# Kernel tuning notes

Measured on AMD Instinct MI355X. Metric: run time of the kernel, lower is better.

The kernel has to match this reference:

```python
import jax, jax.numpy as jnp
from jax import lax
import numpy as np

D_MODEL = 1024
BATCH = 16
SEQ = 2048
DEPTH = 1
DEC_BATCH = 32
DEC_SEQ = 4
PAST_LEN = 16384
PAGE_SIZE = 128

R_HEAD_DIM = 64
R_WIDTH = D_MODEL // 2
R_HEADS = R_WIDTH // R_HEAD_DIM
DECAY_LORA = 64
AAA_LORA = 64
R_SHIFT_WIDTH = 3 * R_WIDTH + DECAY_LORA + AAA_LORA
N_HEAD_DIM = 64
N_WIDTH = D_MODEL - R_WIDTH
N_HEADS = N_WIDTH // N_HEAD_DIM
N_KV_HEADS = 2
N_GROUP = N_HEADS // N_KV_HEADS
N_BRANCH = 3
KV_SLOTS = 2 * N_BRANCH
CMP_BLOCK = 32
CMP_STRIDE = 16
SEL_BLOCK = 64
SEL_TOPK = 16
WINDOW = 512
SEL_QUERY_BLOCK = 32
WIN_QUERY_BLOCK = 128
MIX_WIDTH = R_WIDTH + N_WIDTH
PROJ_SPLITS = (R_SHIFT_WIDTH, R_WIDTH, N_WIDTH, N_WIDTH, KV_SLOTS * N_KV_HEADS * N_HEAD_DIM, N_BRANCH * N_HEADS)
PROJ_WIDTH = sum(PROJ_SPLITS)
RMS_EPS = 1e-6
GN_EPS = 64e-5
MASK_NEG = -1e30
SEL_BIAS = 1e4
ATTN_SCALE = N_HEAD_DIM ** -0.5


def rms_norm(x, g):
    xf = x.astype(jnp.float32)
    y = xf * lax.rsqrt(jnp.mean(xf * xf, axis=-1, keepdims=True) + RMS_EPS)
    return (y * g.astype(jnp.float32)).astype(x.dtype)


def masked_softmax(s, mask):
    s = jnp.where(mask, s.astype(jnp.float32), MASK_NEG)
    p = jax.nn.softmax(s, axis=-1)
    return jnp.where(mask, p, 0.0)


def split_proj(p):
    offs = np.cumsum((0,) + PROJ_SPLITS)
    return tuple(p[..., int(offs[i]):int(offs[i + 1])] for i in range(len(PROJ_SPLITS)))


def to_heads(q):
    B, T, _ = q.shape
    return q.reshape(B, T, N_KV_HEADS, N_GROUP, N_HEAD_DIM).transpose(0, 2, 3, 1, 4)


def rwkv_mix(z, z_prev, s0, gate, mu_shift, w0, w_decay_up, a0, w_aaa_up, k_k, k_a, r_k, gn_w, gn_b):
    B, T, _ = z.shape
    f32 = jnp.float32
    zp = jnp.concatenate([z_prev[:, None].astype(z.dtype), z[:, :-1]], axis=1)
    zs = z + (zp - z) * mu_shift
    r, k, v, wd, ad = jnp.split(zs, [R_WIDTH, 2 * R_WIDTH, 3 * R_WIDTH, 3 * R_WIDTH + DECAY_LORA], axis=-1)
    w_log = -jax.nn.softplus(-(w0 + jnp.tanh(wd) @ w_decay_up).astype(f32)) - 0.5
    decay = jnp.exp(-jnp.exp(w_log))
    a = jax.nn.sigmoid((a0 + ad @ w_aaa_up).astype(f32))
    hs = (B, T, R_HEADS, R_HEAD_DIM)
    r, k, v, decay, a = (t.astype(f32).reshape(hs) for t in (r, k, v, decay, a))
    hshape = (R_HEADS, R_HEAD_DIM)
    kk = k * k_k.astype(f32).reshape(hshape)
    kk = kk * lax.rsqrt(jnp.maximum(jnp.sum(kk * kk, axis=-1, keepdims=True), 1e-24))
    k = k * (1.0 + (a - 1.0) * k_a.astype(f32).reshape(hshape))

    def step(S, inp):
        r_t, w_t, k_t, v_t, kk_t, a_t = inp
        sa = jnp.einsum('bhij,bhj->bhi', S, kk_t)
        S = (S * w_t[:, :, None, :] - sa[..., None] * (kk_t * a_t)[:, :, None, :]
             + v_t[..., None] * k_t[:, :, None, :])
        return S, jnp.einsum('bhij,bhj->bhi', S, r_t)

    s_fin, y = lax.scan(step, s0.astype(f32), tuple(jnp.moveaxis(t, 1, 0) for t in (r, decay, k, v, kk, a)))
    y = jnp.moveaxis(y, 0, 1)
    yc = y - jnp.mean(y, axis=-1, keepdims=True)
    y = yc * lax.rsqrt(jnp.mean(yc * yc, axis=-1, keepdims=True) + GN_EPS)
    y = y * gn_w.astype(f32).reshape(hshape) + gn_b.astype(f32).reshape(hshape)
    y = y + jnp.sum(r * k * r_k.astype(f32).reshape(hshape), axis=-1, keepdims=True) * v
    out = y.reshape(B, T, R_WIDTH).astype(z.dtype) * jax.nn.silu(gate)
    return out, s_fin, z[:, -1]


def compress(kv, w_pos, w_mix):
    B, L = kv.shape[:2]
    n_sub = CMP_BLOCK // CMP_STRIDE
    n_chunk = L // CMP_STRIDE
    n_cmp = n_chunk - n_sub + 1
    c = kv[:, :n_chunk * CMP_STRIDE].reshape(B, n_chunk, CMP_STRIDE, 2, N_KV_HEADS, N_HEAD_DIM)
    wp = w_pos.reshape(2, n_sub, CMP_STRIDE, N_HEAD_DIM)
    pooled = jnp.einsum('bjpekd,epd->bjekd', c[:, 0:n_cmp], wp[:, 0])
    for m in range(1, n_sub):
        pooled = pooled + jnp.einsum('bjpekd,epd->bjekd', c[:, m:m + n_cmp], wp[:, m])
    return jnp.einsum('bjekd,edf->bjekf', pooled, w_mix)


def compressed_attn(q, kc, qpos):
    n_cmp = kc.shape[1]
    kend = jnp.arange(n_cmp) * CMP_STRIDE + (CMP_BLOCK - 1)
    mask = kend[None, :] <= qpos[:, None]
    s = jnp.einsum('bkgtd,bjkd->bkgtj', q, kc[:, :, 0]) * ATTN_SCALE
    p = masked_softmax(s, mask)
    o = jnp.einsum('bkgtj,bjkd->bkgtd', p.astype(q.dtype), kc[:, :, 1])
    return o, jnp.sum(p, axis=2)


def select_blocks(imp, qpos, total_len):
    n_cmp = imp.shape[-1]
    n_sel = -(-total_len // SEL_BLOCK)
    cs = jnp.arange(n_cmp) * CMP_STRIDE
    ss = jnp.arange(n_sel) * SEL_BLOCK
    overlap = ((cs[:, None] < ss[None, :] + SEL_BLOCK) & (cs[:, None] + CMP_BLOCK > ss[None, :])).astype(jnp.float32)
    score = jnp.einsum('bktj,js->bkts', imp, overlap)
    cur = (qpos // SEL_BLOCK)[:, None]
    sid = jnp.arange(n_sel)[None, :]
    valid = sid <= cur
    forced = (sid == 0) | (sid == cur) | (sid == cur - 1)
    score = jnp.where(valid, score + jnp.where(forced, SEL_BIAS, 0.0), -SEL_BIAS)
    vals, idx = lax.top_k(score, min(SEL_TOPK, n_sel))
    return idx, vals > -0.5 * SEL_BIAS


def selected_attn(q, ks, vs, idx, valid, qpos):
    B, KV, T, K = idx.shape
    kpos = idx[..., None] * SEL_BLOCK + jnp.arange(SEL_BLOCK)
    mask = (valid[..., None] & (kpos <= qpos[:, None, None])).reshape(B, KV, 1, T, K * SEL_BLOCK)
    ks = ks.reshape(B, KV, T, K * SEL_BLOCK, N_HEAD_DIM)
    vs = vs.reshape(B, KV, T, K * SEL_BLOCK, N_HEAD_DIM)
    s = jnp.einsum('bkgtd,bktnd->bkgtn', q, ks) * ATTN_SCALE
    p = masked_softmax(s, mask)
    return jnp.einsum('bkgtn,bktnd->bkgtd', p.astype(q.dtype), vs)


def selected_prompt_attn(q, kv_sel, idx, valid, qpos):
    B, T = kv_sel.shape[:2]
    n_sel = T // SEL_BLOCK
    blocks = kv_sel.reshape(B, n_sel, SEL_BLOCK, 2, N_KV_HEADS, N_HEAD_DIM).transpose(0, 4, 1, 2, 3, 5)
    bk, bv = blocks[..., 0, :], blocks[..., 1, :]
    bi = jnp.arange(B)[:, None, None, None]
    gi = jnp.arange(N_KV_HEADS)[None, :, None, None]
    nq = T // SEL_QUERY_BLOCK

    def split(t, ax):
        return jnp.moveaxis(t.reshape(t.shape[:ax] + (nq, SEL_QUERY_BLOCK) + t.shape[ax + 1:]), ax, 0)

    def chunk(args):
        qc, ic, vc, pc = args
        return selected_attn(qc, bk[bi, gi, ic], bv[bi, gi, ic], ic, vc, pc)

    out = lax.map(chunk, (split(q, 3), split(idx, 2), split(valid, 2), qpos.reshape(nq, SEL_QUERY_BLOCK)))
    return jnp.moveaxis(out, 0, 3).reshape(B, N_KV_HEADS, N_GROUP, T, N_HEAD_DIM)


def selected_sample_attn(q, kv_new, cache, page_table, idx, valid, qpos):
    B, T = kv_new.shape[:2]
    bpp = PAGE_SIZE // SEL_BLOCK
    n_past = page_table.shape[1] * bpp
    pool = cache.reshape(cache.shape[0] * bpp, SEL_BLOCK, cache.shape[2], N_KV_HEADS, N_HEAD_DIM)
    n_tail = -(-T // SEL_BLOCK)
    tail = jnp.pad(kv_new, ((0, 0), (0, n_tail * SEL_BLOCK - T), (0, 0), (0, 0), (0, 0)))
    tail = tail.reshape(B, n_tail, SEL_BLOCK, 2, N_KV_HEADS, N_HEAD_DIM).transpose(0, 4, 1, 2, 3, 5)
    bi = jnp.arange(B)[:, None, None, None]
    gi = jnp.arange(N_KV_HEADS)[None, :, None, None]
    ip = jnp.minimum(idx, n_past - 1)
    phys = page_table[bi, ip // bpp] * bpp + ip % bpp
    past_rows = pool[phys, :, 2:4, gi]
    tail_rows = tail[bi, gi, jnp.clip(idx - n_past, 0, n_tail - 1)]
    rows = jnp.where((idx < n_past)[..., None, None, None], past_rows.astype(tail_rows.dtype), tail_rows)
    return selected_attn(q, rows[..., 0, :], rows[..., 1, :], idx, valid, qpos)


def window_attn(q, kw, qpos, kpos):
    mask = (kpos[None, :] <= qpos[:, None]) & (kpos[None, :] > qpos[:, None] - WINDOW) & (kpos[None, :] >= 0)
    s = jnp.einsum('bkgtd,bskd->bkgts', q, kw[:, :, 0]) * ATTN_SCALE
    p = masked_softmax(s, mask)
    return jnp.einsum('bkgts,bskd->bkgtd', p.astype(q.dtype), kw[:, :, 1])


def window_prompt_attn(q, kv_win):
    B, T = kv_win.shape[:2]
    padded = jnp.pad(kv_win, ((0, 0), (WINDOW, 0), (0, 0), (0, 0), (0, 0)))
    nq = T // WIN_QUERY_BLOCK

    def chunk(i):
        start = i * WIN_QUERY_BLOCK
        kw = lax.dynamic_slice_in_dim(padded, start, WINDOW + WIN_QUERY_BLOCK, axis=1)
        qc = lax.dynamic_slice_in_dim(q, start, WIN_QUERY_BLOCK, axis=3)
        qpos = start + jnp.arange(WIN_QUERY_BLOCK)
        kpos = start - WINDOW + jnp.arange(WINDOW + WIN_QUERY_BLOCK)
        return window_attn(qc, kw, qpos, kpos)

    out = lax.map(chunk, jnp.arange(nq))
    return jnp.moveaxis(out, 0, 3).reshape(B, N_KV_HEADS, N_GROUP, T, N_HEAD_DIM)


def mixer_out(y_r, o_c, o_s, o_w, gl, gate_n, w_out):
    B, T, _ = y_r.shape
    g = jax.nn.sigmoid(gl.astype(jnp.float32)).reshape(B, T, N_BRANCH, N_KV_HEADS, N_GROUP)
    g = g.transpose(2, 0, 3, 4, 1)[..., None]
    o = g[0] * o_c + g[1] * o_s + g[2] * o_w
    o = o.transpose(0, 3, 1, 2, 4).reshape(B, T, N_WIDTH).astype(y_r.dtype) * jax.nn.silu(gate_n)
    return jnp.concatenate([y_r, o], axis=-1) @ w_out


def prompt_layer(x, norm_g, w_in, mu_shift, w0, w_decay_up, a0, w_aaa_up, k_k, k_a, r_k, gn_w, gn_b,
                 w_cmp_pos, w_cmp_mix, w_out):
    B, T, _ = x.shape
    zr, gate_r, q, gate_n, kv, gl = split_proj(rms_norm(x, norm_g) @ w_in)
    y_r, wkv, shift = rwkv_mix(zr, jnp.zeros((B, R_SHIFT_WIDTH), zr.dtype),
                               jnp.zeros((B, R_HEADS, R_HEAD_DIM, R_HEAD_DIM), jnp.float32), gate_r,
                               mu_shift, w0, w_decay_up, a0, w_aaa_up, k_k, k_a, r_k, gn_w, gn_b)
    kv = kv.reshape(B, T, KV_SLOTS, N_KV_HEADS, N_HEAD_DIM)
    qh = to_heads(q)
    qpos = jnp.arange(T)
    o_c, imp = compressed_attn(qh, compress(kv[:, :, 0:2], w_cmp_pos, w_cmp_mix), qpos)
    idx, valid = select_blocks(imp, qpos, T)
    o_s = selected_prompt_attn(qh, kv[:, :, 2:4], idx, valid, qpos)
# ... rest of the reference not shown
```

## Files before the change

kernel.hip:

```cpp
#include <hip/hip_runtime.h>
#include <cstdint>
#include <cstdio>
#include <cmath>

#ifndef DUPMASK
#define DUPMASK 0
#endif
#ifndef MK_N_LAUNCHES
#define MK_N_LAUNCHES 1
#endif

constexpr int DM = 1024, BATCH = 16, SEQ = 2048, DECB = 32, DECT = 4, PAST = 16384;
constexpr int MP = BATCH * SEQ;
constexpr int MS = DECB * DECT;
constexpr int MTOT = MP + MS;
constexpr int MPAD = 33024;
constexpr int NPROJ = 3992, NP = 4096;
constexpr int ZW = 1664;
constexpr int C_R = 0, C_K = 512, C_V = 1024, C_WD = 1536, C_AD = 1600, C_GL = 1664, C_GR = 1792, C_Q = 2304, C_GN = 2816, C_KV = 3328;
constexpr float QSCALE = 0.125f * 1.4426950408889634f;
constexpr size_t O_YP = 0;
constexpr size_t O_YS = O_YP + (size_t)MP * DM;
constexpr size_t O_KVP = O_YS + (size_t)MS * DM;
constexpr size_t O_KVS = O_KVP + (size_t)MP * 512;
// ... 86 lines not shown
    int nM, nN, nwg, G, c;
    __host__ __device__ void init(int M, int N, int G_, int c_) { nM = M / BM; nN = N / BM; nwg = nM * nN; G = G_; c = c_; }
    __host__ __device__ bool next(int i, Unit& u) const {
        const long L = (long)i * G + c; if (L >= nwg) return false;
        int wgid = (int)L; { const int q = nwg / NXCD, r = nwg % NXCD, xcd = wgid % NXCD, off = wgid / NXCD; wgid = (xcd < r ? xcd * (q + 1) : r * (q + 1) + (xcd - r) * q) + off; }
        const int nig = WGM * nN, gid = wgid / nig, fm = gid * WGM, gsz = (nM - fm) < WGM ? (nM - fm) : WGM;
        u.pm = fm + ((wgid % nig) % gsz); u.pn = (wgid % nig) / gsz; return true;
    }
    __device__ __forceinline__ void a_ready(const Unit&) const {}
    __device__ __forceinline__ void done(const Unit&) const {}
};

struct EpiIn {
    static constexpr bool PERM = true, AFTER_DRAIN = false;
    bf16_t* PJ; const float* RS; float* out;
    __device__ __forceinline__ void operator()(const f32x4 (&acc)[2][2][4][2], const Unit& u, int wr, int wc, int fr, int fq) const {
        const int pn = u.pn;
        const float qs = (pn == 9 || pn == 10) ? QSCALE : 1.0f;
#pragma unroll
        for (int ai = 0; ai < 2; ++ai)
#pragma unroll
            for (int m = 0; m < 4; ++m) {
                const int row = u.pm * BM + ai * HALF + wr * 64 + m * 16 + fr;
                const float rs = RS[row];
                const float rq = rs * qs;
#pragma unroll
                for (int bj = 0; bj < 2; ++bj) {
                    const int col0 = pn * BM + bj * HALF + wc * 32 + 8 * fq;
                    const f32x4 a0 = acc[ai][bj][m][0], a1 = acc[ai][bj][m][1];
                    u32x4 w; w.x = cvtpk(a0[0] * rq, a0[1] * rq); w.y = cvtpk(a0[2] * rq, a0[3] * rq); w.z = cvtpk(a1[0] * rq, a1[1] * rq); w.w = cvtpk(a1[2] * rq, a1[3] * rq);
                    if (!(pn == 13)) *(u32x4*)(PJ + (size_t)row * NP + col0) = w;
                    if (row < MTOT) {
                        if (pn >= 13) {
                            const f32x4 v0 = a0 * rs, v1 = a1 * rs;
                            const int c = col0 - C_KV;
                            if (c < 512) { float* o = out + O_KVP + (size_t)row * 512 + c; *(f32x4*)o = v0; *(f32x4*)(o + 4) = v1; }
                            else {
                                const int cw = c - 512;
                                if (row < MP) { const int t = row & 2047, b = row >> 11; if (t >= 1536) { float* o = out + O_WINP + ((size_t)b * 512 + (t - 1536)) * 256 + cw; *(f32x4*)o = v0; *(f32x4*)(o + 4) = v1; } }
                                else { const int r2 = row - MP, t = r2 & 3, b = r2 >> 2; float* o = out + O_WINS + ((size_t)b * 512 + 508 + t) * 256 + cw; *(f32x4*)o = v0; *(f32x4*)(o + 4) = v1; }
                            }
                        } else if (pn <= 6 && col0 < ZW) {
                            if (row < MP) { if ((row & 2047) == 2047) { float* o = out + O_SHP + (size_t)(row >> 11) * ZW + col0; *(f32x4*)o = a0 * rs; *(f32x4*)(o + 4) = a1 * rs; } }
                            else { const int r2 = row - MP; if ((r2 & 3) == 3) { float* o = out + O_SHS + (size_t)(r2 >> 2) * ZW + col0; *(f32x4*)o = a0 * rs; *(f32x4*)(o + 4) = a1 * rs; } }
                        }
                    }
                }
            }
    }
};
struct EpiOut {
    static constexpr bool PERM = true, AFTER_DRAIN = false;
    const bf16_t* xb; bf16_t* yb;
    __device__ __forceinline__ void operator()(const f32x4 (&acc)[2][2][4][2], const Unit& u, int wr, int wc, int fr, int fq) const {
#pragma unroll
        for (int ai = 0; ai < 2; ++ai)
#pragma unroll
            for (int m = 0; m < 4; ++m) {
                const int row = u.pm * BM + ai * HALF + wr * 64 + m * 16 + fr;
                const bf16_t* xr = xb + (size_t)row * DM;
#pragma unroll
                for (int bj = 0; bj < 2; ++bj) {
                    const int col0 = u.pn * BM + bj * HALF + wc * 32 + 8 * fq;
                    const u32x4 xw = *(const u32x4*)(xr + col0);
                    const f32x4 x0 = (f32x4){bflo(xw.x), bfhi(xw.x), bflo(xw.y), bfhi(xw.y)} + acc[ai][bj][m][0], x1 = (f32x4){bflo(xw.z), bfhi(xw.z), bflo(xw.w), bfhi(xw.w)} + acc[ai][bj][m][1];
                    u32x4 w; w.x = cvtpk(x0[0], x0[1]); w.y = cvtpk(x0[2], x0[3]); w.z = cvtpk(x1[0], x1[1]); w.w = cvtpk(x1[2], x1[3]);
                    *(u32x4*)(yb + (size_t)row * DM + col0) = w;
                }
            }
    }
};
template <class Epi, class Sched, bool ALIGN_EPI = false, bool SP2 = false>
__device__ __forceinline__ void gemm_phase(PG8_LAS unsigned char* lds, const Gemm g, const Sched& S, const Epi& E) {
    const int tid = threadIdx.x, wid = __builtin_amdgcn_readfirstlane(tid >> 6), lane = tid & 63, wr = wid >> 2, wc = wid & 3, fr = lane & 15, fq = lane >> 4;
    const int K = g.K, nt = K / BK;
    unsigned voffA[2], voffB[2];
#pragma unroll
    for (int i = 0; i < 2; ++i) { int R, C; stage_rc(tid * 16 + i * 8192, R, C); const int Rb = Epi::PERM ? ((R & ~31) + perm32(R & 31)) : R;
        voffA[i] = (unsigned)(R * K + C) * 2u; voffB[i] = (unsigned)(Rb * K + C) * 2u; }
    const size_t kstep = (size_t)(BK * 2);
    const size_t hstep = (size_t)HALF * K * 2;
    const size_t tstep = 2 * hstep;
    const unsigned ldsw = (unsigned)wid * 1024u;
    const int aoff = lds_byte(wr * 64 + fr, fq * 8), boff = lds_byte(wc * 32 + fr, fq * 8);
#define PG8_SA(b, h) (((b) * 2 + (h)) * HTB)
#define PG8_SB(b, h) ((4 + (b) * 2 + (h)) * HTB)
#define PG8_STAGE(bufoff, gbase, voff) do { _Pragma("unroll") for (int _i = 0; _i < 2; ++_i) \
        __builtin_amdgcn_global_load_lds((const unsigned*)((const char*)(gbase) + (voff)[_i]), (PG8_LAS unsigned*)(lds + (bufoff) + ldsw + _i * 8192), 16, 0, 0); } while (0)
// ... 216 lines not shown
    if (n < 3328) return 2688 + (n - 2816);
    return 3200 + (n - 3328);
}
__device__ __forceinline__ void transpose_item(const float* W, int ldw, const float* gscale, bool permute, bf16_t* WT, int K, LAS float* scr, int item, int nblk, int lane) {
    const int kb = item / nblk, nb = item % nblk, k0 = 64 * kb, n0 = 32 * nb;
    const int n = n0 + (lane & 31); const int oc = permute ? orig_col(n) : n;
#pragma unroll 8
    for (int i = 0; i < 32; ++i) {
        const int kk = 2 * i + (lane >> 5); float v = 0.f;
        if (oc >= 0) { v = W[(size_t)(k0 + kk) * ldw + oc]; if (gscale) v *= gscale[k0 + kk]; }
        scr[kk * 33 + (lane & 31)] = v;
    }
    asm volatile("s_waitcnt lgkmcnt(0)" ::: "memory");
    const int c = lane & 7;
#pragma unroll
    for (int j = 0; j < 4; ++j) {
        const int nn = (lane >> 3) + 8 * j; const LAS float* s = scr + (8 * c) * 33 + nn;
        u32x4 o; o.x = cvtpk(s[0 * 33], s[1 * 33]); o.y = cvtpk(s[2 * 33], s[3 * 33]); o.z = cvtpk(s[4 * 33], s[5 * 33]); o.w = cvtpk(s[6 * 33], s[7 * 33]);
        *(u32x4*)(WT + (size_t)(n0 + nn) * K + k0 + 8 * c) = o;
    }
    asm volatile("s_waitcnt lgkmcnt(0)" ::: "memory");
}

struct RowsPrompt { const float* kvp; __device__ __forceinline__ const float* operator()(int b, int pos) const { return kvp + ((size_t)(b * 2048 + pos)) * 512; } };
struct RowsSample { const float* cache; const int* pt; __device__ __forceinline__ const float* operator()(int b, int pos) const { const int pg = pt[b * 128 + (pos >> 7)]; return cache + ((size_t)pg * 128 + (pos & 127)) * 512; } };

constexpr int CMP_WP = 0, CMP_WT = 16384, CMP_X = 34816, CMP_PA = 53248, CMP_PB = 87040, CMP_END = 120832, CMP_LD = 72;
__device__ __forceinline__ void load_cmp_consts(const Ctx& C, LAS unsigned char* lds) {
    LAS float* wp = (LAS float*)(lds + CMP_WP); LAS bf16_t* wt = (LAS bf16_t*)(lds + CMP_WT);
    for (int i = C.tid; i < 2 * 32 * 64; i += 512) wp[i] = C.wpos[i];
    for (int i = C.tid; i < 2 * 64 * 64; i += 512) { const int e = i >> 12, d = (i >> 6) & 63, f = i & 63; wt[(e * 64 + f) * CMP_LD + d] = f2bf(C.wmix[i]); }
    LDS_BAR();
}
struct CmpW { f32x4 w1[16], w2[16]; };
__device__ __forceinline__ void load_cmp_w(const Ctx& C, CmpW& W) {
    const int e4 = C.lane >> 5, d0 = (4 * C.lane) & 63;
#pragma unroll
    for (int p = 0; p < 16; ++p) { W.w1[p] = *(const f32x4*)(C.wpos + (e4 * 32 + p) * 64 + d0); W.w2[p] = *(const f32x4*)(C.wpos + (e4 * 32 + 16 + p) * 64 + d0); }
}
template <class Rows>
__device__ __forceinline__ void compress_item(const Rows& R, int b, int j0, int nj, LAS unsigned char* lds, bf16_t* outK, bf16_t* outV, int jpitch, int tid, int lane, int wid, const CmpW& W) {
    LAS float* PA = (LAS float*)(lds + CMP_PA); LAS float* PB = (LAS float*)(lds + CMP_PB);
    for (int cl = wid; cl <= nj; cl += 8) {
        const float* base = R(b, 16 * (j0 + cl)) + 4 * lane;
        f32x4 v[16];
#pragma unroll
        for (int p = 0; p < 16; ++p) v[p] = __builtin_nontemporal_load((const f32x4*)(base + (size_t)p * 512));
        f32x4 a = (f32x4){0.f, 0.f, 0.f, 0.f}, bb = a;
#pragma unroll
        for (int p = 0; p < 16; ++p) { a += v[p] * W.w1[p]; bb += v[p] * W.w2[p]; }
        *(LAS f32x4*)(PA + cl * 256 + 4 * lane) = a; *(LAS f32x4*)(PB + cl * 256 + 4 * lane) = bb;
    }
    LDS_BAR();
    {
        LAS bf16_t* X = (LAS bf16_t*)(lds + CMP_X);
#pragma unroll
        for (int k = 0; k < 4; ++k) {
            const int i = tid + 512 * k, jj = i >> 6, c4 = i & 63, col = 4 * c4, e = col >> 7, kvh = (col >> 6) & 1, d = col & 63;
            f32x4 p = (f32x4){0.f, 0.f, 0.f, 0.f};
            if (jj < nj) p = *(const LAS f32x4*)(PA + jj * 256 + col) + *(const LAS f32x4*)(PB + (jj + 1) * 256 + col);
            u32x2 w; w.x = cvtpk(p.x, p.y); w.y = cvtpk(p.z, p.w);
            *(LAS u32x2*)(X + (e * 64 + 2 * jj + kvh) * CMP_LD + d) = w;
        }
    }
    LDS_BAR();
    {
        const int r32 = lane & 31, hi = lane >> 5, e = wid >> 2, tm = (wid >> 1) & 1, tn = wid & 1;
        const LAS char* A = (const LAS char*)(lds + CMP_X) + e * 64 * CMP_LD * 2; const LAS char* Bt = (const LAS char*)(lds + CMP_WT) + e * 64 * CMP_LD * 2;
        f32x16 acc = (f32x16){};
#pragma unroll
        for (int ks = 0; ks < 4; ++ks) {
            const bf16x8 af = *(const LAS bf16x8*)(A + ((32 * tm + r32) * CMP_LD + 16 * ks + 8 * hi) * 2), bf = *(const LAS bf16x8*)(Bt + ((32 * tn + r32) * CMP_LD + 16 * ks + 8 * hi) * 2);
            acc = __builtin_amdgcn_mfma_f32_32x32x16_bf16(af, bf, acc, 0, 0, 0);
        }
// ... 20 lines not shown
        const int which = i >> 15, r = i & 32767, n = r >> 6, c = r & 63;
        const float v = (which ? C.wau : C.wdu)[c * 512 + n];
        (which ? C.WauT : C.WduT)[n * 64 + c] = f2bf(v);
    }
    for (int m4 = C.gw * 4; m4 < MTOT; m4 += C.NGW * 4) {
        f32x4 v[4][4]; float ss[4];
#pragma unroll
        for (int q = 0; q < 4; ++q) {
            const int m = m4 + q;
            const float* xr = m < MP ? C.xp + (size_t)m * DM : C.xs + (size_t)(m - MP) * DM;
#pragma unroll
            for (int j = 0; j < 4; ++j) v[q][j] = *(const f32x4*)(xr + 4 * (C.lane + 64 * j));
        }
#pragma unroll
        for (int q = 0; q < 4; ++q) {
            float a = 0.f;
#pragma unroll
            for (int j = 0; j < 4; ++j) a += (v[q][j].x * v[q][j].x + v[q][j].y * v[q][j].y) + (v[q][j].z * v[q][j].z + v[q][j].w * v[q][j].w);
            ss[q] = wave_sum_dpp(a);
        }
#pragma unroll
        for (int q = 0; q < 4; ++q) {
            const int m = m4 + q;
            if (C.lane == 0) C.RS[m] = 1.0f / sqrtf(ss[q] * (1.0f / DM) + 1e-6f);
#pragma unroll
            for (int j = 0; j < 4; ++j) { u32x2 o; o.x = cvtpk(v[q][j].x, v[q][j].y); o.y = cvtpk(v[q][j].z, v[q][j].w); *(u32x2*)(C.XB + (size_t)m * DM + 4 * (C.lane + 64 * j)) = o; }
        }
    }
    for (int i = C.bid * 512 + C.tid; i < DECB * 508 * 64; i += C.G * 512) {
        const int b = i / (508 * 64), rem = i % (508 * 64), r = rem >> 6, c4 = rem & 63;
        *(f32x4*)(C.out + O_WINS + ((size_t)b * 512 + r) * 256 + c4 * 4) = *(const f32x4*)(C.win + ((size_t)b * 512 + r + 4) * 256 + c4 * 4);
    }
}

__device__ __forceinline__ float zshift(const Ctx& C, int m, int col) {
    const float z = bf2f(C.PJ[(size_t)m * NP + col]);
    float zp;
    if (m < MP) { zp = (m & 2047) ? bf2f(C.PJ[(size_t)(m - 1) * NP + col]) : 0.f; }
    else { const int r = m - MP; zp = (r & 3) ? bf2f(C.PJ[(size_t)(m - 1) * NP + col]) : C.sshift[(size_t)(r >> 2) * ZW + col]; }
    return z + (zp - z) * C.mu[col];
}
__device__ __forceinline__ void p2_compress_prompt(const Ctx& C, LAS unsigned char* lds, int first, int stride) {
    __syncthreads();
    load_cmp_consts(C, lds);
    CmpW W; load_cmp_w(C, W);
    RowsPrompt R{C.out + O_KVP};
    for (int it = first; it < BATCH * 16; it += stride) {
        const int b = it >> 4, j0 = (it & 15) * 8; const int nj = (127 - j0) < 8 ? (127 - j0) : 8;
        compress_item(R, b, j0, nj, lds, C.CMPK_P, C.CMPV_P, 128, C.tid, C.lane, C.wid, W);
// ... 660 lines not shown
            pw3 = (u32x4){cvtpk(c1[8], c1[9]), cvtpk(c1[10], c1[11]), cvtpk(c1[12], c1[13]), cvtpk(c1[14], c1[15])};
            SB(); MF_L(pw2); MF_O(0, pw2, 2); MF_O(1, pw2, 6); MF_L(pw3); MF_O(0, pw3, 3); MF_O(1, pw3, 7);
#undef SB
#undef MF_L
#undef MF_O
            slot = (slot == 2) ? 0 : slot + 1;
        }
        asm volatile("s_waitcnt lgkmcnt(0)" ::: "memory");
        if (br == 0) {
            int tid_o = C.tid; asm volatile("" : "+v"(tid_o));
            const int tid = tid_o, lane = tid & 63, r32 = lane & 31, hi = lane >> 5;
            if (qb < 16) {
                LDS_BAR();
                if (tid <= 64) selm[tid] = (2u << qb) - 1u;
            } else {
#pragma unroll
                for (int r = 0; r < 16; ++r) wsf[crow(r, hi)] = lacc[r];
                asm volatile("s_waitcnt lgkmcnt(0)" ::: "memory");
                const float lrow = wsf[r32];
                asm volatile("s_waitcnt lgkmcnt(0)" ::: "memory");
                const float invl = lrow > 0.f ? 1.0f / lrow : 0.f;
#pragma unroll 1
                for (int t2 = 0; t2 < 2; ++t2) {
                    f32x16 p0 = negm, p1 = negm;
                    {
                        const LAS char* Ks = lds + OFF_K + t2 * 8192;
                        bf16x8 ka[8];
#pragma unroll
                        for (int d0 = 0; d0 < 4; ++d0) {
                            ka[2 * d0] = *(const LAS bf16x8*)(Ks + (2 * d0 + hi) * 1024 + r32 * 16);
                            ka[2 * d0 + 1] = *(const LAS bf16x8*)(Ks + (2 * d0 + hi) * 1024 + 512 + r32 * 16);
                        }
                        __builtin_amdgcn_sched_barrier(0);
#pragma unroll
                        for (int d0 = 0; d0 < 4; ++d0) {
                            p0 = __builtin_amdgcn_mfma_f32_32x32x16_bf16(ka[2 * d0], qr[d0], p0, 0, 0, 0);
                            p1 = __builtin_amdgcn_mfma_f32_32x32x16_bf16(ka[2 * d0 + 1], qr[d0], p1, 0, 0, 0);
                        }
                    }
                    const int lh = jmax - t2 * 64 - 4 * hi;
#pragma unroll
                    for (int r = 0; r < 16; ++r) {
                        const int c = (r & 3) + 8 * (r >> 2);
                        p0[r] = (c <= lh) ? ex2(p0[r]) * invl : 0.f;
                        p1[r] = (c + 32 <= lh) ? ex2(p1[r]) * invl : 0.f;
                    }
#pragma unroll 1
                    for (int gg = 0; gg < 4; ++gg) {
                        if (g == gg) {
#pragma unroll
                            for (int r = 0; r < 16; ++r) {
                                const int idx = (32 * th + r32) * IMP_LD + t2 * 64 + crow(r, hi);
                                if (gg == 0) { imp[idx] = p0[r]; imp[idx + 32] = p1[r]; }
                                else { imp[idx] += p0[r]; imp[idx + 32] += p1[r]; }
                            }
                        }
                        LDS_BAR();
                    }
                }
                LAS float* sc = (LAS float*)(lds + OFF_SC);
                const int tl = tid >> 3, sub = tid & 7;
                float my[4];
#pragma unroll
                for (int k = 0; k < 4; ++k) {
                    const int sx = sub * 4 + k; float v = 0.f;
#pragma unroll
                    for (int j = 4 * sx - 1; j <= 4 * sx + 3; ++j) if (j >= 0 && j <= 126) v += imp[tl * IMP_LD + j];
                    if (sx > qb) v = -1e4f; else if (sx == 0 || sx == qb || sx == qb - 1) v += 1e4f;
                    my[k] = v; sc[tl * SC_LD + sx] = v;
                }
                LDS_BAR();
                unsigned bits = 0u;
#pragma unroll
                for (int k = 0; k < 4; ++k) {
                    const int sx = sub * 4 + k; int rank = 0;
                    for (int s2 = 0; s2 < 32; ++s2) { const float ov = sc[tl * SC_LD + s2]; rank += ((ov > my[k]) || (ov == my[k] && s2 < sx)) ? 1 : 0; }
                    if (rank < 16 && sx <= qb) bits |= 1u << sx;
                }
                bits |= __shfl_xor(bits, 1); bits |= __shfl_xor(bits, 2); bits |= __shfl_xor(bits, 4);
                if (sub == 0) selm[tl] = bits;
                unsigned wb = bits; wb |= __shfl_xor(wb, 8); wb |= __shfl_xor(wb, 16); wb |= __shfl_xor(wb, 32);
                if (lane == 0) selm[72 + wid] = wb;
            }
            LDS_BAR();
            mysel = selm[32 * th + r32];
            if (qb < 16) usel = selm[64];
            else { const u32x4 wa = *(const LAS u32x4*)(selm + 72), wb4 = *(const LAS u32x4*)(selm + 76); usel = (wa.x | wa.y) | (wa.z | wa.w) | (wb4.x | wb4.y) | (wb4.z | wb4.w); }
            usel = (unsigned)__builtin_amdgcn_readfirstlane((int)usel);
        }
        {
        int lane_o = C.lane; asm volatile("" : "+v"(lane_o));
        const int r32 = lane_o & 31, hi = lane_o >> 5;
        if (hi == 0) wsf[r32] = gate;
        asm volatile("s_waitcnt lgkmcnt(0)" ::: "memory");
        if (br == 0) {
#pragma unroll
            for (int r = 0; r < 16; ++r) { const float f = wsf[crow(r, hi)] * ((lacc[r] > 0.f) ? __builtin_amdgcn_rcpf(lacc[r]) : 0.f); stg[crow(r, hi) * 64 + r32] = o[0][r] * f; stg[crow(r, hi) * 64 + 32 + r32] = o[1][r] * f; }
        } else {
#pragma unroll
            for (int r = 0; r < 16; ++r) { const float f = wsf[crow(r, hi)] * ((lacc[r] > 0.f) ? __builtin_amdgcn_rcpf(lacc[r]) : 0.f); stg[crow(r, hi) * 64 + r32] += o[0][r] * f; stg[crow(r, hi) * 64 + 32 + r32] += o[1][r] * f; }
        }
        asm volatile("s_waitcnt lgkmcnt(0)" ::: "memory");
        }
    }
#undef DMA_NEXT12
    {
        int le = lane; asm volatile("" : "+v"(le));
#pragma unroll
        for (int k = 0; k < 4; ++k) {
            const int row = k * 8 + (le >> 3), ch = le & 7;
            const size_t m = (size_t)b * SEQ + t0 + 32 * th + row;
// ... 198 lines not shown
    if (wid < 4) softmax_row(S + wid * SLD, 1024, lane);
    __syncthreads();
    {
        auto vl = [&](int kk, int d4) {
            const int ri = rowidx[kk];
            if (ri >= 0) return *(const f32x4*)(C.cache + (size_t)ri * 512 + 3 * 128 + kvh * 64 + d4 * 4);
            const int r = -1 - ri;
            if (r < 4) return ld4_bf16(PJ + (size_t)(msb + r) * NP + C_KV + 3 * 128 + kvh * 64 + d4 * 4);
            return (f32x4){0.f, 0.f, 0.f, 0.f};
        };
        pv_valu<32>(S, 1024, vl, part, outS + 256, tid);
    }
    if (tid < 256) {
        const int g = tid >> 6, d = tid & 63, h = kvh * 4 + g;
        const float g0 = sigm(bf2f(PJ[m * NP + C_GL + h])), g1 = sigm(bf2f(PJ[m * NP + C_GL + 8 + h])), g2 = sigm(bf2f(PJ[m * NP + C_GL + 16 + h]));
        const float o = g0 * outS[tid] + g1 * outS[256 + tid] + g2 * outS[512 + tid];
        const float gn = bf2f(PJ[m * NP + C_GN + h * 64 + d]);
        C.MIX[m * DM + 512 + h * 64 + d] = f2bf(o * silu(gn));
    }
    __syncthreads();
}
}

__device__ __forceinline__ void p4_attention(const Ctx& C, LAS unsigned char* lds) {
    unsigned* qctr = (unsigned*)(C.ws + WS_CTL) + 64;
    volatile LAS unsigned* slot = (volatile LAS unsigned*)(lds + MISC_OFF) + 16;
    int nxt = 0;
#define Q_ISSUE() do { if (C.tid == 0) nxt = (int)__hip_atomic_fetch_add(qctr, 1u, __ATOMIC_RELAXED, __HIP_MEMORY_SCOPE_AGENT); } while (0)
#define Q_TAKE(dst) do { LDS_BAR(); if (C.tid == 0) slot[0] = (unsigned)nxt; LDS_BAR(); dst = (int)slot[0]; } while (0)
    int id;
    unsigned* sdone = (unsigned*)(C.ws + WS_CTL) + 192;
    if (C.bid < 64) {
        rk::bc_state_pass(C, (LAS char*)lds, C.bid * 2 + (C.wid >> 2));
        asm volatile("s_waitcnt vmcnt(0)" ::: "memory");
        __syncthreads();
        if (C.tid == 0) { __builtin_amdgcn_fence(__ATOMIC_RELEASE, "agent"); asm volatile("s_waitcnt vmcnt(0)" ::: "memory"); __hip_atomic_fetch_add(sdone, 1u, __ATOMIC_RELAXED, __HIP_MEMORY_SCOPE_AGENT); }
    } else if (C.bid < 96) rwkv_sample_unit(C, C.bid - 64, C.wid, (LAS float*)(lds + C.wid * 8704));
    __syncthreads();
    constexpr int RP = 1 + ((DUPMASK >> 12) & 1), RO = 1 + ((DUPMASK >> 14) & 1);
    constexpr int NQ_P = 1024 * RP, NQ_O = 1024 * RO;
    if (C.bid & 1) {
        unsigned* qc2 = (unsigned*)(C.ws + WS_CTL) + 128;
        load_cmp_consts(C, lds);
        CmpW W; load_cmp_w(C, W);
        RowsSample R{C.cache, C.pt};
#pragma unroll 1
        for (;;) {
            __syncthreads(); if (C.tid == 0) slot[0] = __hip_atomic_fetch_add(qc2, 1u, __ATOMIC_RELAXED, __HIP_MEMORY_SCOPE_AGENT); __syncthreads();
            const int q = (int)slot[0]; if (q >= 1024) break;
            const int b = q >> 5, j0 = (q & 31) * 32; const int nj = (1023 - j0) < 32 ? (1023 - j0) : 32;
            compress_item(R, b, j0, nj, lds, C.CMPK_S, C.CMPV_S, 1024, C.tid, C.lane, C.wid, W);
        }
        __builtin_amdgcn_s_waitcnt(0x0F70);
    }
    Q_ISSUE(); Q_TAKE(id);
#pragma unroll 1
    while (id < NQ_P) { Q_ISSUE(); const int q = id & 1023, qb = 31 - (q >> 5), bk = q & 31; att::attn_prompt_unit(C, (LAS char*)lds, bk >> 1, bk & 1, qb); Q_TAKE(id); }
    if (id < NQ_P + NQ_O) {
        if (C.tid == 0) {
            unsigned sp = 0;
            while (__hip_atomic_load(sdone, __ATOMIC_RELAXED, __HIP_MEMORY_SCOPE_AGENT) < 64u) { __builtin_amdgcn_s_sleep(4); if (++sp > (1u << 22)) break; }
            __builtin_amdgcn_fence(__ATOMIC_ACQUIRE, "agent");
            asm volatile("s_waitcnt vmcnt(0)" ::: "memory");
        }
        __syncthreads();
    }
    LAS float* cst = (LAS float*)lds;
    if (id < NQ_P + NQ_O) {
        for (int i = C.tid; i < 512; i += 512) { cst[i] = C.mu[C_V + i]; cst[512 + i] = C.gn_w[i]; cst[1024 + i] = C.gn_b[i]; }
        __syncthreads();
    }
#pragma unroll 1
    while (id < NQ_P + NQ_O) { Q_ISSUE(); const int p = (id - NQ_P) & 1023; rk::bc_output_wave(C, p >> 3, (p & 7) * 4 + (C.wid >> 1), C.wid & 1, cst); Q_TAKE(id); }
    for (int i = C.bid * 512 + C.tid; i < DECB * 2 * 64; i += C.G * 512) { const int bk = i >> 6, d = i & 63; C.CMPK_S[((size_t)bk * 1024 + 1023) * 64 + d] = 0; C.CMPV_S[((size_t)bk * 1024 + 1023) * 64 + d] = 0; }
#undef Q_ISSUE
#undef Q_TAKE
}

__device__ __forceinline__ void p5_sample_attention(const Ctx& C, LAS unsigned char* lds) {
    constexpr int RS = 1 + ((DUPMASK >> 13) & 1);
    for (int p = C.bid; p < 256 * RS; p += C.G) { const int u = p & 255; att::attn_sample_unit(C, (LAS char*)lds, u >> 3, (u >> 2) & 1, u & 3); }
}

__device__ __forceinline__ void p6_final_norm(const Ctx& C) {
    f32x4 gq[4];
#pragma unroll
    for (int j = 0; j < 4; ++j) gq[j] = *(const f32x4*)(C.final_g + 4 * (C.lane + 64 * j));
    const bf16_t* yb = (const bf16_t*)(C.ws + WS_YB);
    for (int m4 = C.gw * 4; m4 < MP; m4 += C.NGW * 4) {
        f32x4 v[4][4]; float rs[4];
#pragma unroll
        for (int q = 0; q < 4; ++q)
#pragma unroll
            for (int j = 0; j < 4; ++j) { const u32x2 w = *(const u32x2*)(yb + (size_t)(m4 + q) * DM + 4 * (C.lane + 64 * j)); v[q][j] = (f32x4){bflo(w.x), bfhi(w.x), bflo(w.y), bfhi(w.y)}; }
#pragma unroll
        for (int q = 0; q < 4; ++q) {
            float a = 0.f;
#pragma unroll
            for (int j = 0; j < 4; ++j) a += (v[q][j].x * v[q][j].x + v[q][j].y * v[q][j].y) + (v[q][j].z * v[q][j].z + v[q][j].w * v[q][j].w);
            rs[q] = 1.0f / sqrtf(wave_sum_dpp(a) * (1.0f / DM) + 1e-6f);
        }
#pragma unroll
        for (int q = 0; q < 4; ++q)
#pragma unroll
            for (int j = 0; j < 4; ++j) *(f32x4*)(C.out + (size_t)(m4 + q) * DM + 4 * (C.lane + 64 * j)) = v[q][j] * rs[q] * gq[j];
    }
    for (int m = MP + C.gw; m < MTOT; m += C.NGW) {
        float* y = C.out + (size_t)m * DM; f32x4 v[4]; float a = 0.f;
#pragma unroll
        for (int j = 0; j < 4; ++j) { v[j] = *(const f32x4*)(y + 4 * (C.lane + 64 * j)); a += (v[j].x * v[j].x + v[j].y * v[j].y) + (v[j].z * v[j].z + v[j].w * v[j].w); }
        const float rs = 1.0f / sqrtf(wave_sum_dpp(a) * (1.0f / DM) + 1e-6f);
#pragma unroll
        for (int j = 0; j < 4; ++j) *(f32x4*)(y + 4 * (C.lane + 64 * j)) = v[j] * rs * gq[j];
    }
}

struct Args { const void* in[23]; float* out; unsigned char* ws; int ph_lo, ph_hi; };
constexpr int N_PHASES = 8;
__global__ void __launch_bounds__(512, 2) fwd(Args args) {
    extern __shared__ __attribute__((aligned(16))) unsigned char lds_raw[];
    LAS unsigned char* lds = (LAS unsigned char*)lds_raw;
    Ctx C;
    C.xp = (const float*)args.in[0]; C.xs = (const float*)args.in[1]; C.cache = (const float*)args.in[2]; C.win = (const float*)args.in[3];
    C.swkv = (const float*)args.in[4]; C.sshift = (const float*)args.in[5]; C.pt = (const int*)args.in[6];
    C.norm_g = (const float*)args.in[7]; C.w_in = (const float*)args.in[8]; C.mu = (const float*)args.in[9]; C.w0 = (const float*)args.in[10];
    C.wdu = (const float*)args.in[11]; C.a0 = (const float*)args.in[12]; C.wau = (const float*)args.in[13]; C.k_k = (const float*)args.in[14];
    C.k_a = (const float*)args.in[15]; C.r_k = (const float*)args.in[16]; C.gn_w = (const float*)args.in[17]; C.gn_b = (const float*)args.in[18];
    C.wpos = (const float*)args.in[19]; C.wmix = (const float*)args.in[20]; C.w_out = (const float*)args.in[21]; C.final_g = (const float*)args.in[22];
// ... 5 lines not shown
    C.RWkk = (float*)(ws + WS_RW); C.RWw = (float*)(ws + WS_RW + RW_STRIDE); C.RWb = (float*)(ws + WS_RW + 2 * RW_STRIDE);
    C.RWk = (float*)(ws + WS_RW + 3 * RW_STRIDE); C.RWr = (float*)(ws + WS_RW + 4 * RW_STRIDE); C.RWv = (float*)(ws + WS_RW + 5 * RW_STRIDE);
    C.tid = threadIdx.x; C.lane = C.tid & 63; C.wid = __builtin_amdgcn_readfirstlane(C.tid >> 6); C.bid = blockIdx.x; C.G = gridDim.x;
    C.gw = C.bid * 8 + C.wid; C.NGW = C.G * 8;

    volatile LAS unsigned* MISC = (volatile LAS unsigned*)(lds + MISC_OFF);
    if (C.tid < 64) MISC[C.tid] = 0u;
    __syncthreads();
    const int lo = args.ph_lo, hi = args.ph_hi;
    const bool one = (hi - lo) > 1;
    XcdBarrier bar; bar.bar = (unsigned*)(ws + WS_CTL) + 1024; bar.x = 0; bar.st = nullptr;
    if (one) bar = xcd_barrier_post((unsigned*)(ws + WS_CTL) + 1024, MISC + 8);
#ifndef PHMASK
#define PHMASK 0xff
#endif
#define REP(k) for (int rep_ = 0; rep_ < 1 + ((DUPMASK >> (k)) & 1); ++rep_)
#define IN(k) (((PHMASK >> (k)) & 1) && lo <= (k) && (k) < hi)
#define SEAM(k) do { if (IN(k) && IN((k) + 1 + ((k) == 2))) { xcd_barrier(bar); if ((DUPMASK >> 15) & 1) { xcd_barrier(bar); xcd_barrier(bar); } } } while (0)

    if (IN(0)) REP(0) { p0_prologue(C, lds); __syncthreads(); }
    SEAM(0);
    if (IN(1)) REP(1) {
        sample_gemm(C.XB + (size_t)MP * DM, C.WinT, NP / 32, C.bid, C.G, C.wid, C.lane, lds, [&](int row, int col, float a) {
            const int m = MP + row, t = row & 3, b = row >> 2; const float rs = C.RS[m];
            const float v = a * rs;
            C.PJ[(size_t)m * NP + col] = f2bf((col >= C_Q && col < C_GN) ? v * QSCALE : v);
            if (col >= C_KV) { const int c = col - C_KV; if (c < 512) C.out[O_KVS + (size_t)row * 512 + c] = v; else C.out[O_WINS + ((size_t)b * 512 + 508 + t) * 256 + (c - 512)] = v; }
            else if (col < ZW && t == 3) C.out[O_SHS + (size_t)b * ZW + col] = v;
        });
        pg8::Gemm g{C.XB, C.WinT, MP, NP, DM}; pg8::StaticOrder S; S.init(MP, NP, C.G, C.bid);
        pg8::EpiIn E{C.PJ, C.RS, C.out};
        pg8::gemm_phase<pg8::EpiIn, pg8::StaticOrder, true, true>(lds, g, S, E);
        __syncthreads();
    }
    SEAM(1);
    if (IN(2)) { p2_rwkv_chunks(C, lds);
#if (DUPMASK >> 8) & 1
        p2_rwkv_chunks(C, lds);
#endif
        p2_compress_prompt(C, lds, C.bid, C.G);
    }
    SEAM(2);
    if (IN(4)) { p4_attention(C, lds); }
    SEAM(4);
    if (IN(5)) { p5_sample_attention(C, lds); }
    SEAM(5);
    if (IN(6)) REP(5) {
        sample_gemm(C.MIX + (size_t)MP * DM, C.WoutT, DM / 32, C.bid, C.G, C.wid, C.lane, lds, [&](int row, int col, float a) {
            C.out[O_YS + (size_t)row * DM + col] = C.xs[(size_t)row * DM + col] + a;
        });
        pg8::Gemm g{C.MIX, C.WoutT, MP, DM, DM}; pg8::StaticOrder S; S.init(MP, DM, C.G, C.bid);
        pg8::EpiOut E{C.XB, (bf16_t*)(C.ws + WS_YB)};
        pg8::gemm_phase<pg8::EpiOut, pg8::StaticOrder, true, true>(lds, g, S, E);
        __syncthreads();
    }
    SEAM(6);
    if (IN(7)) { p6_final_norm(C); }
#undef IN
#undef SEAM
}

extern "C" void kernel_launch(void* const* d_in, const int* in_sizes, int n_in, void* d_out, int out_size, void* d_ws, size_t ws_size, hipStream_t stream) {
    static int grid = 0;
    if (grid == 0) {
        if (n_in != 23 || (size_t)out_size != O_END || ws_size < WS_END) { fprintf(stderr, "kernel_launch: unexpected shapes: n_in %d out %d ws %zu\n", n_in, out_size, ws_size); grid = -1; return; }
        int dev = 0, cus = 0, per_cu = 0;
        if (hipGetDevice(&dev) != hipSuccess || hipDeviceGetAttribute(&cus, hipDeviceAttributeMultiprocessorCount, dev) != hipSuccess) { grid = -1; return; }
        if (hipFuncSetAttribute((const void*)fwd, hipFuncAttributeMaxDynamicSharedMemorySize, LDS_BYTES) != hipSuccess) { fprintf(stderr, "kernel_launch: hipFuncSetAttribute failed\n"); grid = -1; return; }
        if (hipOccupancyMaxActiveBlocksPerMultiprocessor(&per_cu, (const void*)fwd, 512, LDS_BYTES) != hipSuccess || per_cu < 1) fprintf(stderr, "kernel_launch: occupancy query says %d\n", per_cu);
        (void)hipGetLastError();
        grid = cus;
    }
    if (grid < 0) return;
    (void)hipMemsetAsync((char*)d_ws + WS_CTL, 0, CTL_BYTES, stream);
    Args a{};
// ... 12 lines not shown
```

Before: 1.138 ms.

## Replace grid seam with compress-done counter, double-buffer compress loads, normalize XB in prologue

Several changes at once. The prologue now stores normalized XB and the RMS value instead of its inverse, so the input-GEMM epilogue drops the per-row scale and the output epilogue rescales the residual by rms. Compress streamers are restricted to a subset of blocks, prefetch page-table entries, and double-buffer their global loads. They signal completion through an atomic counter, which replaces the grid barrier between prompt attention and sample attention. Smaller edits: selection-mask union via an LDS atomicOr, a shared qk helper with max subtraction, and nontemporal stores in the final norm. The spin-wait counter adds a dependency on correct counting, and some streamer blocks may idle.

```diff
diff --git a/kernel.hip b/kernel.hip
--- a/kernel.hip
+++ b/kernel.hip
@@ -132,8 +132,8 @@
 #pragma unroll
             for (int m = 0; m < 4; ++m) {
                 const int row = u.pm * BM + ai * HALF + wr * 64 + m * 16 + fr;
-                const float rs = RS[row];
-                const float rq = rs * qs;
+                const float rs = 1.0f;
+                const float rq = qs;
 #pragma unroll
                 for (int bj = 0; bj < 2; ++bj) {
                     const int col0 = pn * BM + bj * HALF + wc * 32 + 8 * fq;
@@ -161,7 +161,7 @@
 };
 struct EpiOut {
     static constexpr bool PERM = true, AFTER_DRAIN = false;
-    const bf16_t* xb; bf16_t* yb;
+    const bf16_t* xb; bf16_t* yb; const float* rms;
     __device__ __forceinline__ void operator()(const f32x4 (&acc)[2][2][4][2], const Unit& u, int wr, int wc, int fr, int fq) const {
 #pragma unroll
         for (int ai = 0; ai < 2; ++ai)
@@ -169,11 +169,12 @@
             for (int m = 0; m < 4; ++m) {
                 const int row = u.pm * BM + ai * HALF + wr * 64 + m * 16 + fr;
                 const bf16_t* xr = xb + (size_t)row * DM;
+                const float rm = rms[row];
 #pragma unroll
                 for (int bj = 0; bj < 2; ++bj) {
                     const int col0 = u.pn * BM + bj * HALF + wc * 32 + 8 * fq;
                     const u32x4 xw = *(const u32x4*)(xr + col0);
-                    const f32x4 x0 = (f32x4){bflo(xw.x), bfhi(xw.x), bflo(xw.y), bfhi(xw.y)} + acc[ai][bj][m][0], x1 = (f32x4){bflo(xw.z), bfhi(xw.z), bflo(xw.w), bfhi(xw.w)} + acc[ai][bj][m][1];
+                    const f32x4 x0 = (f32x4){bflo(xw.x), bfhi(xw.x), bflo(xw.y), bfhi(xw.y)} * rm + acc[ai][bj][m][0], x1 = (f32x4){bflo(xw.z), bfhi(xw.z), bflo(xw.w), bfhi(xw.w)} * rm + acc[ai][bj][m][1];
                     u32x4 w; w.x = cvtpk(x0[0], x0[1]); w.y = cvtpk(x0[2], x0[3]); w.z = cvtpk(x1[0], x1[1]); w.w = cvtpk(x1[2], x1[3]);
                     *(u32x4*)(yb + (size_t)row * DM + col0) = w;
                 }
@@ -436,8 +437,18 @@
     asm volatile("s_waitcnt lgkmcnt(0)" ::: "memory");
 }
 
-struct RowsPrompt { const float* kvp; __device__ __forceinline__ const float* operator()(int b, int pos) const { return kvp + ((size_t)(b * 2048 + pos)) * 512; } };
-struct RowsSample { const float* cache; const int* pt; __device__ __forceinline__ const float* operator()(int b, int pos) const { const int pg = pt[b * 128 + (pos >> 7)]; return cache + ((size_t)pg * 128 + (pos & 127)) * 512; } };
+struct RowsPrompt { const float* kvp;
+    __device__ __forceinline__ void prep(int, int, int (&)[5]) const {}
+    __device__ __forceinline__ const float* at(int b, int pos, int, const int (&)[5]) const { return kvp + ((size_t)(b * 2048 + pos)) * 512; } };
+struct RowsSample { const float* cache; const int* pt;
+    __device__ __forceinline__ void prep(int b, int pos0, int (&pg)[5]) const {
+#pragma unroll
+        for (int k = 0; k < 5; ++k) { const int pi = (pos0 >> 7) + k; pg[k] = pt[b * 128 + (pi < 127 ? pi : 127)]; }
+    }
+    __device__ __forceinline__ const float* at(int b, int pos, int pos0, const int (&pg)[5]) const {
+        const int k = (pos >> 7) - (pos0 >> 7);
+        const int p = (k == 0) ? pg[0] : (k == 1) ? pg[1] : (k == 2) ? pg[2] : (k == 3) ? pg[3] : pg[4];
+        return cache + ((size_t)p * 128 + (pos & 127)) * 512; } };
 
 constexpr int CMP_WP = 0, CMP_WT = 16384, CMP_X = 34816, CMP_PA = 53248, CMP_PB = 87040, CMP_END = 120832, CMP_LD = 72;
 __device__ __forceinline__ void load_cmp_consts(const Ctx& C, LAS unsigned char* lds) {
@@ -455,15 +466,32 @@
 template <class Rows>
 __device__ __forceinline__ void compress_item(const Rows& R, int b, int j0, int nj, LAS unsigned char* lds, bf16_t* outK, bf16_t* outV, int jpitch, int tid, int lane, int wid, const CmpW& W) {
     LAS float* PA = (LAS float*)(lds + CMP_PA); LAS float* PB = (LAS float*)(lds + CMP_PB);
-    for (int cl = wid; cl <= nj; cl += 8) {
-        const float* base = R(b, 16 * (j0 + cl)) + 4 * lane;
-        f32x4 v[16];
-#pragma unroll
-        for (int p = 0; p < 16; ++p) v[p] = __builtin_nontemporal_load((const f32x4*)(base + (size_t)p * 512));
-        f32x4 a = (f32x4){0.f, 0.f, 0.f, 0.f}, bb = a;
-#pragma unroll
-        for (int p = 0; p < 16; ++p) { a += v[p] * W.w1[p]; bb += v[p] * W.w2[p]; }
-        *(LAS f32x4*)(PA + cl * 256 + 4 * lane) = a; *(LAS f32x4*)(PB + cl * 256 + 4 * lane) = bb;
+    {
+        int pgs[5]; R.prep(b, 16 * j0, pgs);
+        const LAS float* wl = (const LAS float*)(lds + CMP_WP) + (lane >> 5) * 32 * 64 + ((4 * lane) & 63);
+        auto ld = [&](f32x4 (&v)[16], int c) {
+            const float* base = R.at(b, 16 * (j0 + c), 16 * j0, pgs) + 4 * lane;
+#pragma unroll
+            for (int p = 0; p < 16; ++p) v[p] = __builtin_nontemporal_load((const f32x4*)(base + (size_t)p * 512));
+        };
+        auto pool = [&](const f32x4 (&v)[16], int c) {
+            f32x4 a = (f32x4){0.f, 0.f, 0.f, 0.f}, bb = a;
+#pragma unroll
+            for (int p = 0; p < 16; ++p) { a += v[p] * *(const LAS f32x4*)(wl + p * 64); bb += v[p] * *(const LAS f32x4*)(wl + (16 + p) * 64); }
+            *(LAS f32x4*)(PA + c * 256 + 4 * lane) = a; *(LAS f32x4*)(PB + c * 256 + 4 * lane) = bb;
+        };
+        int cl = wid;
+        f32x4 va[16], vb[16];
+        if (cl <= nj) ld(va, cl);
+#pragma unroll 1
+        while (cl <= nj) {
+            if (cl + 8 <= nj) ld(vb, cl + 8);
+            pool(va, cl);
+            if (cl + 8 > nj) break;
+            if (cl + 16 <= nj) ld(va, cl + 16);
+            pool(vb, cl + 8);
+            cl += 16;
+        }
     }
     LDS_BAR();
     {
@@ -530,9 +558,10 @@
 #pragma unroll
         for (int q = 0; q < 4; ++q) {
             const int m = m4 + q;
-            if (C.lane == 0) C.RS[m] = 1.0f / sqrtf(ss[q] * (1.0f / DM) + 1e-6f);
-#pragma unroll
-            for (int j = 0; j < 4; ++j) { u32x2 o; o.x = cvtpk(v[q][j].x, v[q][j].y); o.y = cvtpk(v[q][j].z, v[q][j].w); *(u32x2*)(C.XB + (size_t)m * DM + 4 * (C.lane + 64 * j)) = o; }
+            const float rms = sqrtf(ss[q] * (1.0f / DM) + 1e-6f), rs = 1.0f / rms;
+            if (C.lane == 0) C.RS[m] = rms;
+#pragma unroll
+            for (int j = 0; j < 4; ++j) { const f32x4 t = v[q][j] * rs; u32x2 o; o.x = cvtpk(t.x, t.y); o.y = cvtpk(t.z, t.w); *(u32x2*)(C.XB + (size_t)m * DM + 4 * (C.lane + 64 * j)) = o; }
         }
     }
     for (int i = C.bid * 512 + C.tid; i < DECB * 508 * 64; i += C.G * 512) {
@@ -1239,28 +1268,13 @@
                 const float invl = lrow > 0.f ? 1.0f / lrow : 0.f;
 #pragma unroll 1
                 for (int t2 = 0; t2 < 2; ++t2) {
-                    f32x16 p0 = negm, p1 = negm;
-                    {
-                        const LAS char* Ks = lds + OFF_K + t2 * 8192;
-                        bf16x8 ka[8];
-#pragma unroll
-                        for (int d0 = 0; d0 < 4; ++d0) {
-                            ka[2 * d0] = *(const LAS bf16x8*)(Ks + (2 * d0 + hi) * 1024 + r32 * 16);
-                            ka[2 * d0 + 1] = *(const LAS bf16x8*)(Ks + (2 * d0 + hi) * 1024 + 512 + r32 * 16);
-                        }
-                        __builtin_amdgcn_sched_barrier(0);
-#pragma unroll
-                        for (int d0 = 0; d0 < 4; ++d0) {
-                            p0 = __builtin_amdgcn_mfma_f32_32x32x16_bf16(ka[2 * d0], qr[d0], p0, 0, 0, 0);
-                            p1 = __builtin_amdgcn_mfma_f32_32x32x16_bf16(ka[2 * d0 + 1], qr[d0], p1, 0, 0, 0);
-                        }
-                    }
-                    const int lh = jmax - t2 * 64 - 4 * hi;
+                    f32x16 p0, p1; qk(p0, p1, lds + OFF_K + t2 * 8192, qr, r32, hi);
+                    const int lim_hi = jmax - t2 * 64;
 #pragma unroll
                     for (int r = 0; r < 16; ++r) {
-                        const int c = (r & 3) + 8 * (r >> 2);
-                        p0[r] = (c <= lh) ? ex2(p0[r]) * invl : 0.f;
-                        p1[r] = (c + 32 <= lh) ? ex2(p1[r]) * invl : 0.f;
+                        const int c = crow(r, hi);
+                        p0[r] = (c <= lim_hi) ? ex2(p0[r] - m_run) * invl : 0.f;
+                        p1[r] = (c + 32 <= lim_hi) ? ex2(p1[r] - m_run) * invl : 0.f;
                     }
 #pragma unroll 1
                     for (int gg = 0; gg < 4; ++gg) {
@@ -1276,6 +1290,7 @@
                     }
                 }
                 LAS float* sc = (LAS float*)(lds + OFF_SC);
+                if (tid == 0) selm[64] = 0u;
                 const int tl = tid >> 3, sub = tid & 7;
                 float my[4];
 #pragma unroll
@@ -1295,15 +1310,10 @@
                     if (rank < 16 && sx <= qb) bits |= 1u << sx;
                 }
                 bits |= __shfl_xor(bits, 1); bits |= __shfl_xor(bits, 2); bits |= __shfl_xor(bits, 4);
-                if (sub == 0) selm[tl] = bits;
-                unsigned wb = bits; wb |= __shfl_xor(wb, 8); wb |= __shfl_xor(wb, 16); wb |= __shfl_xor(wb, 32);
-                if (lane == 0) selm[72 + wid] = wb;
+                if (sub == 0) { selm[tl] = bits; atomicOr((unsigned*)&selm[64], bits); }
             }
             LDS_BAR();
-            mysel = selm[32 * th + r32];
-            if (qb < 16) usel = selm[64];
-            else { const u32x4 wa = *(const LAS u32x4*)(selm + 72), wb4 = *(const LAS u32x4*)(selm + 76); usel = (wa.x | wa.y) | (wa.z | wa.w) | (wb4.x | wb4.y) | (wb4.z | wb4.w); }
-            usel = (unsigned)__builtin_amdgcn_readfirstlane((int)usel);
+            mysel = selm[32 * th + r32]; usel = selm[64];
         }
         {
         int lane_o = C.lane; asm volatile("" : "+v"(lane_o));
@@ -1548,6 +1558,8 @@
 }
 }
 
+__device__ __forceinline__ int cmp_streamer_index(int bid) { const int g = bid >> 3; return ((g & 1) && g >= 13 && g <= 27) ? ((g - 13) >> 1) * 8 + (bid & 7) : -1; }
+__device__ __forceinline__ int cmp_streamer_count(int G) { int n = 0; for (int g = 13; g <= 27; g += 2) { const int r = G - g * 8; n += r <= 0 ? 0 : (r < 8 ? r : 8); } return n; }
 __device__ __forceinline__ void p4_attention(const Ctx& C, LAS unsigned char* lds) {
     unsigned* qctr = (unsigned*)(C.ws + WS_CTL) + 64;
     volatile LAS unsigned* slot = (volatile LAS unsigned*)(lds + MISC_OFF) + 16;
@@ -1565,11 +1577,12 @@
     __syncthreads();
     constexpr int RP = 1 + ((DUPMASK >> 12) & 1), RO = 1 + ((DUPMASK >> 14) & 1);
     constexpr int NQ_P = 1024 * RP, NQ_O = 1024 * RO;
-    if (C.bid & 1) {
+    if (cmp_streamer_index(C.bid) >= 0) {
         unsigned* qc2 = (unsigned*)(C.ws + WS_CTL) + 128;
         load_cmp_consts(C, lds);
         CmpW W; load_cmp_w(C, W);
         RowsSample R{C.cache, C.pt};
+        for (int i = cmp_streamer_index(C.bid) * 512 + C.tid; i < DECB * 2 * 64; i += cmp_streamer_count(C.G) * 512) { const int bk = i >> 6, d = i & 63; C.CMPK_S[((size_t)bk * 1024 + 1023) * 64 + d] = 0; C.CMPV_S[((size_t)bk * 1024 + 1023) * 64 + d] = 0; }
 #pragma unroll 1
         for (;;) {
             __syncthreads(); if (C.tid == 0) slot[0] = __hip_atomic_fetch_add(qc2, 1u, __ATOMIC_RELAXED, __HIP_MEMORY_SCOPE_AGENT); __syncthreads();
@@ -1578,6 +1591,8 @@
             compress_item(R, b, j0, nj, lds, C.CMPK_S, C.CMPV_S, 1024, C.tid, C.lane, C.wid, W);
         }
         __builtin_amdgcn_s_waitcnt(0x0F70);
+        __syncthreads();
+        if (C.tid == 0) { __builtin_amdgcn_fence(__ATOMIC_RELEASE, "agent"); asm volatile("s_waitcnt vmcnt(0)" ::: "memory"); __hip_atomic_fetch_add((unsigned*)(C.ws + WS_CTL) + 224, 1u, __ATOMIC_RELAXED, __HIP_MEMORY_SCOPE_AGENT); }
     }
     Q_ISSUE(); Q_TAKE(id);
 #pragma unroll 1
@@ -1598,13 +1613,20 @@
     }
 #pragma unroll 1
     while (id < NQ_P + NQ_O) { Q_ISSUE(); const int p = (id - NQ_P) & 1023; rk::bc_output_wave(C, p >> 3, (p & 7) * 4 + (C.wid >> 1), C.wid & 1, cst); Q_TAKE(id); }
-    for (int i = C.bid * 512 + C.tid; i < DECB * 2 * 64; i += C.G * 512) { const int bk = i >> 6, d = i & 63; C.CMPK_S[((size_t)bk * 1024 + 1023) * 64 + d] = 0; C.CMPV_S[((size_t)bk * 1024 + 1023) * 64 + d] = 0; }
 #undef Q_ISSUE
 #undef Q_TAKE
 }
 
 __device__ __forceinline__ void p5_sample_attention(const Ctx& C, LAS unsigned char* lds) {
     constexpr int RS = 1 + ((DUPMASK >> 13) & 1);
+    __syncthreads();
+    if (C.tid == 0) {
+        unsigned* cdone = (unsigned*)(C.ws + WS_CTL) + 224; unsigned sp = 0;
+        while (__hip_atomic_load(cdone, __ATOMIC_RELAXED, __HIP_MEMORY_SCOPE_AGENT) < (unsigned)cmp_streamer_count(C.G)) { __builtin_amdgcn_s_sleep(4); if (++sp > (1u << 22)) break; }
+        __builtin_amdgcn_fence(__ATOMIC_ACQUIRE, "agent");
+        asm volatile("s_waitcnt vmcnt(0)" ::: "memory");
+    }
+    __syncthreads();
     for (int p = C.bid; p < 256 * RS; p += C.G) { const int u = p & 255; att::attn_sample_unit(C, (LAS char*)lds, u >> 3, (u >> 2) & 1, u & 3); }
 }
 
@@ -1629,7 +1651,7 @@
 #pragma unroll
         for (int q = 0; q < 4; ++q)
 #pragma unroll
-            for (int j = 0; j < 4; ++j) *(f32x4*)(C.out + (size_t)(m4 + q) * DM + 4 * (C.lane + 64 * j)) = v[q][j] * rs[q] * gq[j];
+            for (int j = 0; j < 4; ++j) __builtin_nontemporal_store(v[q][j] * rs[q] * gq[j], (f32x4*)(C.out + (size_t)(m4 + q) * DM + 4 * (C.lane + 64 * j)));
     }
     for (int m = MP + C.gw; m < MTOT; m += C.NGW) {
         float* y = C.out + (size_t)m * DM; f32x4 v[4]; float a = 0.f;
@@ -1681,8 +1703,8 @@
     SEAM(0);
     if (IN(1)) REP(1) {
         sample_gemm(C.XB + (size_t)MP * DM, C.WinT, NP / 32, C.bid, C.G, C.wid, C.lane, lds, [&](int row, int col, float a) {
-            const int m = MP + row, t = row & 3, b = row >> 2; const float rs = C.RS[m];
-            const float v = a * rs;
+            const int m = MP + row, t = row & 3, b = row >> 2;
+            const float v = a;
             C.PJ[(size_t)m * NP + col] = f2bf((col >= C_Q && col < C_GN) ? v * QSCALE : v);
             if (col >= C_KV) { const int c = col - C_KV; if (c < 512) C.out[O_KVS + (size_t)row * 512 + c] = v; else C.out[O_WINS + ((size_t)b * 512 + 508 + t) * 256 + (c - 512)] = v; }
             else if (col < ZW && t == 3) C.out[O_SHS + (size_t)b * ZW + col] = v;
@@ -1701,7 +1723,6 @@
     }
     SEAM(2);
     if (IN(4)) { p4_attention(C, lds); }
-    SEAM(4);
     if (IN(5)) { p5_sample_attention(C, lds); }
     SEAM(5);
     if (IN(6)) REP(5) {
@@ -1709,7 +1730,7 @@
             C.out[O_YS + (size_t)row * DM + col] = C.xs[(size_t)row * DM + col] + a;
         });
         pg8::Gemm g{C.MIX, C.WoutT, MP, DM, DM}; pg8::StaticOrder S; S.init(MP, DM, C.G, C.bid);
-        pg8::EpiOut E{C.XB, (bf16_t*)(C.ws + WS_YB)};
+        pg8::EpiOut E{C.XB, (bf16_t*)(C.ws + WS_YB), C.RS};
         pg8::gemm_phase<pg8::EpiOut, pg8::StaticOrder, true, true>(lds, g, S, E);
         __syncthreads();
     }
```

After: 1.099 ms. 3.5% less time.
